# Kernel optimization log

Measured on AMD Instinct MI355X. Metric: run time of the kernel, lower is better.

## Reference

```python
import jax, jax.numpy as jnp
from jax import lax

D_MODEL = 2048
BATCH = 1
SEQ = 16384
DEPTH = 1

HEAD_DIM = 128
ROPE_THETA = 10000.0
Q_BLOCK = 128
LN_EPS = 1e-5
DEEPNORM_ALPHA = (2 * DEPTH) ** 0.25
DEEPNORM_BETA = (8 * DEPTH) ** -0.25
FFN_HIDDEN = 256 * ((8 * D_MODEL // 3 + 255) // 256)

NSA_HEADS = 8
NSA_KV_GROUPS = 2
NSA_HPG = NSA_HEADS // NSA_KV_GROUPS
CMP_BLOCK = 32
CMP_STRIDE = 16
CMP_HIDDEN = 2 * HEAD_DIM
SEL_BLOCK = 64
SEL_TOPK = 16
WIN = 512

DIL_PATTERNS = ((128, 1), (512, 4), (2048, 16))
N_DIL = len(DIL_PATTERNS)
DIL_HPG = 4
DIL_HEADS = N_DIL * DIL_HPG

NSA_Q_W = NSA_HEADS * HEAD_DIM
NSA_KV_W = NSA_KV_GROUPS * HEAD_DIM
NSA_GATE_W = NSA_HEADS * 3
DIL_W = DIL_HEADS * HEAD_DIM
IN_SIZES = (NSA_Q_W, NSA_KV_W, NSA_KV_W, NSA_KV_W, NSA_KV_W, NSA_KV_W, NSA_KV_W, NSA_GATE_W,
            DIL_W, DIL_W, DIL_W, D_MODEL, D_MODEL)
IN_WIDTH = sum(IN_SIZES)
BRANCH_A_W = NSA_HEADS * HEAD_DIM
BRANCH_B_W = DIL_HPG * HEAD_DIM


def _layer_norm(x, g, b):
    xf = x.astype(jnp.float32)
    mu = jnp.mean(xf, -1, keepdims=True)
    var = jnp.mean(jnp.square(xf - mu), -1, keepdims=True)
    y = (xf - mu) * lax.rsqrt(var + LN_EPS) * g.astype(jnp.float32) + b.astype(jnp.float32)
    return y.astype(x.dtype)


def _swiglu(x, w_gate, w_up, w_down):
    return (jax.nn.silu(x @ w_gate) * (x @ w_up)) @ w_down


def _rope(x):
    s = x.shape[-2]
    inv = ROPE_THETA ** (-jnp.arange(0, HEAD_DIM, 2, dtype=jnp.float32) / HEAD_DIM)
    ang = jnp.arange(s, dtype=jnp.float32)[:, None] * inv[None, :]
    cos, sin = jnp.cos(ang), jnp.sin(ang)
    x1, x2 = jnp.split(x.astype(jnp.float32), 2, axis=-1)
    return jnp.concatenate([x1 * cos - x2 * sin, x2 * cos + x1 * sin], -1).astype(x.dtype)


def _masked_softmax(s, mask):
    s = jnp.where(mask, s, -jnp.inf)
    m = jnp.max(s, -1, keepdims=True)
    m = jnp.where(jnp.isfinite(m), m, 0.0)
    e = jnp.exp(s - m)
    d = jnp.sum(e, -1, keepdims=True)
    return e / jnp.where(d > 0, d, 1.0)


def _compress(t, pos, w1, w2):
    s = t.shape[2]
    n_cmp = (s - CMP_BLOCK) // CMP_STRIDE + 1
    idx = jnp.arange(n_cmp)[:, None] * CMP_STRIDE + jnp.arange(CMP_BLOCK)[None, :]
    blk = t[:, :, idx] + pos.astype(t.dtype)
    blk = blk.reshape(blk.shape[:3] + (CMP_BLOCK * HEAD_DIM,))
    return jax.nn.gelu(blk @ w1) @ w2


def _nsa(q, k_cmp, v_cmp, k_slc, v_slc, k_win, v_win, gate_logits,
         ck_pos, ck_w1, ck_w2, cv_pos, cv_w1, cv_w2):
    b, _, s, _ = q.shape
    G, HPG, dh = NSA_KV_GROUPS, NSA_HPG, HEAD_DIM
    scale = dh ** -0.5
    q_plain = q.reshape(b, G, HPG, s, dh)
    q_rot = _rope(q).reshape(b, G, HPG, s, dh)
    kc = _compress(k_cmp, ck_pos, ck_w1, ck_w2)
    vc = _compress(v_cmp, cv_pos, cv_w1, cv_w2)
    n_cmp = kc.shape[2]
    n_sel = s // SEL_BLOCK
    top = min(SEL_TOPK, n_sel)
    cmp_end = jnp.arange(n_cmp) * CMP_STRIDE + CMP_BLOCK - 1
    c0 = jnp.arange(n_cmp) * CMP_STRIDE
    s0 = jnp.arange(n_sel) * SEL_BLOCK
    overlap = jnp.clip(jnp.minimum(c0[:, None] + CMP_BLOCK, s0[None, :] + SEL_BLOCK)
                       - jnp.maximum(c0[:, None], s0[None, :]), 0)
    cmp_to_sel = overlap.astype(jnp.float32) / CMP_STRIDE
    ks = _rope(k_slc).reshape(b, G, n_sel, SEL_BLOCK, dh)
    vs = v_slc.reshape(b, G, n_sel, SEL_BLOCK, dh)
    pad = ((0, 0), (0, 0), (WIN, 0), (0, 0))
    kw = jnp.pad(_rope(k_win), pad)
    vw = jnp.pad(v_win, pad)
    gates = jax.nn.sigmoid(gate_logits.astype(jnp.float32)).reshape(b, s, G, HPG, 3).transpose(0, 2, 3, 1, 4)
    bi = jnp.arange(b)[:, None, None, None]
    gi = jnp.arange(G)[None, :, None, None]
    blk_id = jnp.arange(n_sel)

    def block(i):
        start = i * Q_BLOCK
        t = start + jnp.arange(Q_BLOCK)
        qc = lax.dynamic_slice_in_dim(q_plain, start, Q_BLOCK, axis=3)
        qr = lax.dynamic_slice_in_dim(q_rot, start, Q_BLOCK, axis=3)
        sc = jnp.einsum('bghqd,bgnd->bghqn', qc, kc).astype(jnp.float32) * scale
        pc = _masked_softmax(sc, cmp_end[None, :] <= t[:, None])
        o_cmp = jnp.einsum('bghqn,bgnd->bghqd', pc.astype(vc.dtype), vc)
        imp = jnp.einsum('bghqn,nj->bgqj', pc, cmp_to_sel)
        cur = t // SEL_BLOCK
        valid = blk_id[None, :] <= cur[:, None]
        forced = (blk_id[None, :] == 0) | (blk_id[None, :] == cur[:, None]) | (blk_id[None, :] == cur[:, None] - 1)
        imp = jnp.where(valid, jnp.where(forced, jnp.inf, imp), -jnp.inf)
        _, top_idx = lax.top_k(imp, top)
        k_sel = ks[bi, gi, top_idx].reshape(b, G, Q_BLOCK, top * SEL_BLOCK, dh)
        v_sel = vs[bi, gi, top_idx].reshape(b, G, Q_BLOCK, top * SEL_BLOCK, dh)
        kpos = (top_idx[..., None] * SEL_BLOCK + jnp.arange(SEL_BLOCK)).reshape(b, G, Q_BLOCK, top * SEL_BLOCK)
        sel_mask = kpos <= t[:, None]
        ssl = jnp.einsum('bghqd,bgqkd->bghqk', qr, k_sel).astype(jnp.float32) * scale
        ps = _masked_softmax(ssl, sel_mask[:, :, None])
        o_slc = jnp.einsum('bghqk,bgqkd->bghqd', ps.astype(v_sel.dtype), v_sel)
        kwb = lax.dynamic_slice_in_dim(kw, start, Q_BLOCK + WIN, axis=2)
        vwb = lax.dynamic_slice_in_dim(vw, start, Q_BLOCK + WIN, axis=2)
        wpos = start - WIN + jnp.arange(Q_BLOCK + WIN)
        wmask = (wpos[None, :] >= 0) & (wpos[None, :] <= t[:, None]) & (wpos[None, :] > t[:, None] - WIN)
        sw = jnp.einsum('bghqd,bgkd->bghqk', qr, kwb).astype(jnp.float32) * scale
        pw = _masked_softmax(sw, wmask)
        o_win = jnp.einsum('bghqk,bgkd->bghqd', pw.astype(vwb.dtype), vwb)
        g = lax.dynamic_slice_in_dim(gates, start, Q_BLOCK, axis=3)
        o = g[..., 0:1] * o_cmp + g[..., 1:2] * o_slc + g[..., 2:3] * o_win
        return o.astype(q.dtype)

    out = lax.map(block, jnp.arange(s // Q_BLOCK))
    return out.transpose(1, 0, 4, 2, 3, 5).reshape(b, s, NSA_HEADS * dh)


def _dilated(q, k, v):
    b, _, s, dh = q.shape
    scale = dh ** -0.5
    qg = q.reshape(b, N_DIL, DIL_HPG, s, dh)
    kg = k.reshape(b, N_DIL, DIL_HPG, s, dh)
    vg = v.reshape(b, N_DIL, DIL_HPG, s, dh)

    def block(i):
        start = i * Q_BLOCK
        t = start + jnp.arange(Q_BLOCK)
        qb = lax.dynamic_slice_in_dim(qg, start, Q_BLOCK, axis=3)
        outs, lses = [], []
        for gidx, (win, dil) in enumerate(DIL_PATTERNS):
            n_keys = win // dil + 1
            kpos = t[:, None] - dil * jnp.arange(n_keys)[None, :]
            idx = jnp.maximum(kpos, 0)
            kk = kg[:, gidx][:, :, idx]
            vv = vg[:, gidx][:, :, idx]
            sc = jnp.einsum('bhqd,bhqkd->bhqk', qb[:, gidx], kk).astype(jnp.float32) * scale
            sc = jnp.where(kpos >= 0, sc, -jnp.inf)
            lse = jax.nn.logsumexp(sc, axis=-1)
            p = jnp.exp(sc - lse[..., None])
            outs.append(jnp.einsum('bhqk,bhqkd->bhqd', p.astype(vv.dtype), vv).astype(jnp.float32))
            lses.append(lse)
        w = jax.nn.softmax(jnp.stack(lses), axis=0)
        o = jnp.sum(w[..., None] * jnp.stack(outs), axis=0)
        return o.astype(q.dtype)

    out = lax.map(block, jnp.arange(s // Q_BLOCK))
    return out.transpose(1, 0, 3, 2, 4).reshape(b, s, DIL_HPG * dh)


def _mixer(h, w_in, ck_pos, ck_w1, ck_w2, cv_pos, cv_w1, cv_w2, w_branch_a, w_branch_b, w_o):
    b, s, _ = h.shape
    proj = h @ w_in
    points, acc = [], 0
    for size in IN_SIZES[:-1]:
        acc += size
        points.append(acc)
    (q_a, kc, vc, ksl, vsl, kwn, vwn, g_nsa, q_b, k_b, v_b, g_a, g_b) = jnp.split(proj, points, axis=-1)

    def heads(t, n):
        return t.reshape(b, s, n, HEAD_DIM).transpose(0, 2, 1, 3)

    y_a = _nsa(heads(q_a, NSA_HEADS), heads(kc, NSA_KV_GROUPS), heads(vc, NSA_KV_GROUPS),
               heads(ksl, NSA_KV_GROUPS), heads(vsl, NSA_KV_GROUPS), heads(kwn, NSA_KV_GROUPS),
               heads(vwn, NSA_KV_GROUPS), g_nsa, ck_pos, ck_w1, ck_w2, cv_pos, cv_w1, cv_w2) @ w_branch_a
    y_b = _dilated(_rope(heads(q_b, DIL_HEADS)), _rope(heads(k_b, DIL_HEADS)), heads(v_b, DIL_HEADS)) @ w_branch_b
    merged = jax.nn.sigmoid(g_a) * y_a + jax.nn.sigmoid(g_b) * y_b
    return merged @ w_o


def setup_inputs(seed: int = 0) -> dict:
    key = jax.random.key(seed)
    ks = jax.random.split(key, 26)
    L = DEPTH

    def nrm(k, shape, scale):
        return jax.random.normal(k, shape, jnp.float32) * scale

    def gain(k):
        return 1.0 + nrm(k, (L, D_MODEL), 0.02)

    return {
        "x": nrm(ks[0], (BATCH, SEQ, D_MODEL), 1.0),
        "ffn1_w_gate": nrm(ks[1], (L, D_MODEL, FFN_HIDDEN), D_MODEL ** -0.5),
        "ffn1_w_up": nrm(ks[2], (L, D_MODEL, FFN_HIDDEN), D_MODEL ** -0.5),
        "ffn1_w_down": nrm(ks[3], (L, FFN_HIDDEN, D_MODEL), DEEPNORM_BETA * FFN_HIDDEN ** -0.5),
        "ln_ffn1_g": gain(ks[4]),
        "ln_ffn1_b": nrm(ks[5], (L, D_MODEL), 0.02),
        "w_in": nrm(ks[6], (L, D_MODEL, IN_WIDTH), D_MODEL ** -0.5),
        "cmp_k_pos": nrm(ks[7], (L, CMP_BLOCK, HEAD_DIM), 0.1),
        "cmp_k_w1": nrm(ks[8], (L, CMP_BLOCK * HEAD_DIM, CMP_HIDDEN), (CMP_BLOCK * HEAD_DIM) ** -0.5),
        "cmp_k_w2": nrm(ks[9], (L, CMP_HIDDEN, HEAD_DIM), CMP_HIDDEN ** -0.5),
        "cmp_v_pos": nrm(ks[10], (L, CMP_BLOCK, HEAD_DIM), 0.1),
        "cmp_v_w1": nrm(ks[11], (L, CMP_BLOCK * HEAD_DIM, CMP_HIDDEN), (CMP_BLOCK * HEAD_DIM) ** -0.5),
        "cmp_v_w2": nrm(ks[12], (L, CMP_HIDDEN, HEAD_DIM), CMP_HIDDEN ** -0.5),
        "w_branch_a": nrm(ks[13], (L, BRANCH_A_W, D_MODEL), BRANCH_A_W ** -0.5),
        "w_branch_b": nrm(ks[14], (L, BRANCH_B_W, D_MODEL), BRANCH_B_W ** -0.5),
        "w_o": nrm(ks[15], (L, D_MODEL, D_MODEL), DEEPNORM_BETA * D_MODEL ** -0.5),
        "ln_mix_g": gain(ks[16]),
        "ln_mix_b": nrm(ks[17], (L, D_MODEL), 0.02),
        "ffn2_w_gate": nrm(ks[18], (L, D_MODEL, FFN_HIDDEN), D_MODEL ** -0.5),
        "ffn2_w_up": nrm(ks[19], (L, D_MODEL, FFN_HIDDEN), D_MODEL ** -0.5),
        "ffn2_w_down": nrm(ks[20], (L, FFN_HIDDEN, D_MODEL), DEEPNORM_BETA * FFN_HIDDEN ** -0.5),
        "ln_ffn2_g": gain(ks[21]),
        "ln_ffn2_b": nrm(ks[22], (L, D_MODEL), 0.02),
    }
# ... rest of the reference not shown
```

## Files before the change

### kernel.hip

```cpp
#include <hip/hip_runtime.h>
#include <hip/hip_cooperative_groups.h>
#include <cstdio>
#include <cstdint>
#include <cmath>
namespace cg = cooperative_groups;

#define LAS __attribute__((address_space(3)))
typedef unsigned short bf16_t;
typedef short bf16x8 __attribute__((ext_vector_type(8)));
typedef short s16x4 __attribute__((ext_vector_type(4)));
typedef float f32x4 __attribute__((ext_vector_type(4)));
typedef float f32x2 __attribute__((ext_vector_type(2)));
typedef unsigned u32x4 __attribute__((ext_vector_type(4)));
typedef unsigned u32x2 __attribute__((ext_vector_type(2)));

constexpr int S = 16384, DM = 2048, FF = 5632, NGU = 2 * FF, NWIN = 11520, WIN_SRC = 11288, PLD = 7168, NOLD = 1536;
constexpr float ALPHA = 1.189207115002721f;
constexpr float LN_EPS = 1e-5f;
constexpr float SL2 = 0.08838834764831845f * 1.4426950408889634f;
constexpr int PC_QA = 0, PC_KC = 1024, PC_VC = 1280, PC_KSL = 1536, PC_VSL = 1792, PC_KWN = 2048, PC_VWN = 2304, PC_QB = 2560, PC_KB = 4096, PC_VB = 5632;
constexpr size_t MiB = 1u << 20;
constexpr size_t WS_WAB = 1 * MiB, WS_WO = 13 * MiB, WS_CW1K = 21 * MiB, WS_CW1V = 23 * MiB, WS_CW2K = 25 * MiB, WS_CW2V = 25 * MiB + 65536, WS_CBIAS = 25 * MiB + 131072;
constexpr size_t WS_KC = 26 * MiB, WS_VC = 26 * MiB + 524288, WS_GN = 27 * MiB;
constexpr size_t WS_HF = 32 * MiB, WS_HB = 160 * MiB, WS_BIG = 224 * MiB;
constexpr size_t WS_GU = WS_BIG, WS_DN = WS_BIG + 44 * MiB, WS_ACT = WS_BIG + 66 * MiB;
constexpr size_t WS_PROJ = WS_BIG, WS_ROPE = WS_BIG + 224 * MiB;
constexpr size_t WS_WIN = 466 * MiB, WS_NSAOUT = 466 * MiB, WS_END = 514 * MiB;

constexpr int VROW = 272, VBUF_BYTES = 32 * VROW;
constexpr int IMP_LD = 260;
constexpr int OUT_OFF = VBUF_BYTES + 4 * IMP_LD * 4 + 256 + 512;
constexpr int WAVE_LDS = OUT_OFF + 4096;
constexpr int LDS_BYTES = 147456;

typedef __bf16 bf16x2_t __attribute__((ext_vector_type(2)));
__device__ __forceinline__ unsigned cvt_pk_bf16(float lo, float hi) { f32x2 v = {lo, hi}; bf16x2_t b = __builtin_convertvector(v, bf16x2_t); return __builtin_bit_cast(unsigned, b); }
__device__ __forceinline__ float bf2f(unsigned short b) { return __uint_as_float(((unsigned)b) << 16); }
__device__ __forceinline__ float bflo(unsigned w) { return __uint_as_float(w << 16); }
__device__ __forceinline__ float bfhi(unsigned w) { return __uint_as_float(w & 0xffff0000u); }
__device__ __forceinline__ float fsigmoid(float x) { return __builtin_amdgcn_rcpf(1.f + __expf(-x)); }
__device__ __forceinline__ float wave_sum(float v) {
#pragma unroll
    for (int o = 1; o < 64; o <<= 1) v += __shfl_xor(v, o);
    return v;
}
__device__ __forceinline__ u32x4 pack8(const f32x4 a, const f32x4 b) { u32x4 w; w.x = cvt_pk_bf16(a[0], a[1]); w.y = cvt_pk_bf16(a[2], a[3]); w.z = cvt_pk_bf16(b[0], b[1]); w.w = cvt_pk_bf16(b[2], b[3]); return w; }

namespace pg8 {
constexpr int BM = 256, BK = 64, HALF = 128, HTB = HALF * BK * 2, STAGE_BYTES = 8 * HTB, NXCD = 8, WGM = 8;
__host__ __device__ __forceinline__ int lds_byte(int r, int c) { const int st = (r >> 4) * 2 + (c >> 5), rr = r & 15, cc = c & 31, ob = rr * 64 + cc * 2; return st * 1024 + (ob ^ (((ob >> 9) & 1) << 5)); }
__host__ __device__ __forceinline__ void stage_rc(int b, int& R, int& C) { const int st = b / 1024, sb = b % 1024, swz = sb ^ (((sb >> 9) & 1) << 5); R = (st >> 1) * 16 + swz / 64; C = (st & 1) * 32 + (swz % 64) / 2; }
__host__ __device__ __forceinline__ int perm32(int rho) { const int n = rho >> 4, i = rho & 15; return 8 * (i >> 2) + 4 * n + (i & 3); }
struct Unit { int pm, pn; };
struct Gemm { const bf16_t* A; const bf16_t* Bt; int M, N, K, lda, ldb; };
struct StaticOrder {
    int nM, nN, nwg, G, c;
    __device__ void init(int M, int N, int G_, int c_) { nM = M / BM; nN = N / BM; nwg = nM * nN; G = G_; c = c_; }
    __device__ bool next(int i, Unit& u) const {
        const long L = (long)i * G + c; if (L >= nwg) return false;
        int wgid = (int)L; { const int q = nwg / NXCD, r = nwg % NXCD, xcd = wgid % NXCD, off = wgid / NXCD; wgid = (xcd < r ? xcd * (q + 1) : r * (q + 1) + (xcd - r) * q) + off; }
        const int nig = WGM * nN, gid = wgid / nig, fm = gid * WGM, gsz = (nM - fm) < WGM ? (nM - fm) : WGM;
        u.pm = fm + ((wgid % nig) % gsz); u.pn = (wgid % nig) / gsz; return true;
    }
};
typedef f32x4 Acc[2][2][4][2];

template <class Epi>
__device__ __forceinline__ void gemm_phase(LAS unsigned char* lds, const Gemm g, const StaticOrder& S_, const Epi& E) {
    const int tid = threadIdx.x, wid = __builtin_amdgcn_readfirstlane(tid >> 6), lane = tid & 63, wr = wid >> 2, wc = wid & 3, fr = lane & 15, fq = lane >> 4;
    const int K = g.K, nt = K / BK;
    unsigned voffA[2], voffB[2];
#pragma unroll
    for (int i = 0; i < 2; ++i) { int R, C; stage_rc(tid * 16 + i * 8192, R, C); const int Rb = Epi::PERM ? ((R & ~31) + perm32(R & 31)) : R;
        voffA[i] = (unsigned)(R * g.lda + C) * 2u; voffB[i] = (unsigned)(Rb * g.ldb + C) * 2u; }
    const size_t kstep = (size_t)(BK * 2);
    const size_t hstepA = (size_t)HALF * g.lda * 2, hstepB = (size_t)HALF * g.ldb * 2;
    const size_t tstepA = 2 * hstepA, tstepB = 2 * hstepB;
    const unsigned ldsw = (unsigned)wid * 1024u;
    const int aoff = lds_byte(wr * 64 + fr, fq * 8), boff = lds_byte(wc * 32 + fr, fq * 8);
#define PG8_SA(b, h) (((b) * 2 + (h)) * HTB)
#define PG8_SB(b, h) ((4 + (b) * 2 + (h)) * HTB)
#define PG8_STAGE(bufoff, gbase, voff) do { _Pragma("unroll") for (int _i = 0; _i < 2; ++_i) \
        __builtin_amdgcn_global_load_lds((const unsigned*)((const char*)(gbase) + (voff)[_i]), (LAS unsigned*)(lds + (bufoff) + ldsw + _i * 8192), 16, 0, 0); } while (0)
#define PG8_LDA(dst, b, h) do { _Pragma("unroll") for (int m = 0; m < 4; ++m) _Pragma("unroll") for (int k = 0; k < 2; ++k) dst[m][k] = *(const LAS bf16x8*)(lds + PG8_SA(b, h) + aoff + m * 2048 + k * 1024); } while (0)
#define PG8_LDB(dst, b, h) do { _Pragma("unroll") for (int n = 0; n < 2; ++n) _Pragma("unroll") for (int k = 0; k < 2; ++k) dst[n][k] = *(const LAS bf16x8*)(lds + PG8_SB(b, h) + boff + n * 2048 + k * 1024); } while (0)
#define PG8_MMA(ai, bj, At, Bt) do { __builtin_amdgcn_s_setprio(1); _Pragma("unroll") for (int m = 0; m < 4; ++m) _Pragma("unroll") for (int n = 0; n < 2; ++n) _Pragma("unroll") for (int k = 0; k < 2; ++k) \
        acc[ai][bj][m][n] = __builtin_amdgcn_mfma_f32_16x16x32_bf16(Bt[n][k], At[m][k], acc[ai][bj][m][n], 0, 0, 0); __builtin_amdgcn_s_setprio(0); } while (0)
#define PG8_WAIT_V(n) asm volatile("s_waitcnt vmcnt(" #n ")" ::: "memory")
#define PG8_WAIT_L(n) asm volatile("s_waitcnt lgkmcnt(" #n ")" ::: "memory")
#define PG8_BAR __builtin_amdgcn_s_barrier()
#define PG8_SCHED __builtin_amdgcn_sched_barrier(0)
    Unit cur, nxt; int ui = 0;
    if (!S_.next(0, cur)) return;
    Acc acc;
#pragma unroll
    for (int a = 0; a < 2; ++a)
#pragma unroll
        for (int b = 0; b < 2; ++b)
#pragma unroll
            for (int m = 0; m < 4; ++m)
#pragma unroll
                for (int n = 0; n < 2; ++n) acc[a][b][m][n] = (f32x4){0.f, 0.f, 0.f, 0.f};
    bf16x8 At[4][2], B0[2][2], B1[2][2];
    const char* cA = (const char*)g.A + (size_t)cur.pm * tstepA; const char* cB = (const char*)g.Bt + (size_t)cur.pn * tstepB;
    PG8_STAGE(PG8_SB(0, 0), cB, voffB); PG8_STAGE(PG8_SB(0, 1), cB + hstepB, voffB); PG8_STAGE(PG8_SA(0, 0), cA, voffA); PG8_STAGE(PG8_SA(0, 1), cA + hstepA, voffA);
    if (wr == 1) PG8_BAR;
    PG8_WAIT_V(2); PG8_BAR;
    PG8_STAGE(PG8_SB(1, 0), cB + kstep, voffB); PG8_STAGE(PG8_SA(1, 0), cA + kstep, voffA); PG8_STAGE(PG8_SB(1, 1), cB + hstepB + kstep, voffB);
    PG8_WAIT_V(6); PG8_BAR;
    for (;;) {
        const bool has_next = S_.next(ui + 1, nxt);
        const char* nA = has_next ? (const char*)g.A + (size_t)nxt.pm * tstepA : cA; const char* nB = has_next ? (const char*)g.Bt + (size_t)nxt.pn * tstepB : cB;
        for (int t = 0; t < nt; t += 2) {
            const bool last = (t == nt - 2);
            const char* a1 = cA + (size_t)(t + 1) * kstep;
            const char* a2 = last ? nA : cA + (size_t)(t + 2) * kstep; const char* b2 = last ? nB : cB + (size_t)(t + 2) * kstep;
// ... 220 lines not shown
#pragma unroll
        for (int s = 0; s < 4; ++s) kf[T][s] = *(const bf16x8*)(kp + 32 * s); }
}
__device__ __forceinline__ void load_v(u32x4 (&vr)[8], const bf16_t* __restrict__ Vb, int ld, int pos0, int dpos, int posmax, int l16, int kq) {
#pragma unroll
    for (int i = 0; i < 8; ++i) { const int p = clampi(pos0 + dpos * (4 * i + kq), 0, posmax); vr[i] = *(const u32x4*)(Vb + (size_t)p * ld + 8 * l16); }
}
__device__ __forceinline__ void store_v(const u32x4 (&vr)[8], LAS unsigned char* vbuf, int l16, int kq) {
#pragma unroll
    for (int i = 0; i < 8; ++i) *(LAS u32x4*)(vbuf + (4 * i + kq) * VROW + 16 * l16) = vr[i];
}
template <int MODE, bool SLC, class Desc>
__device__ __forceinline__ void attn_run(const bf16x8 (&qf)[4], const bf16_t* __restrict__ Kb, const bf16_t* __restrict__ Vb, int ld, int dpos, int posmax,
                                         const Desc& desc, int n, int lo_in, int hi, int qi, AState& st, LAS unsigned char* vbuf, int lane, LAS float* imp = nullptr) {
    if (n <= 0) return;
    const int l16 = lane & 15, kq = lane >> 4;
    u32x4 kr[8];
    int dcur = desc(0);
    load_v(kr, Kb, ld, SLC ? (dcur & 0xfffff) : dcur, dpos, posmax, l16, kq);
#pragma unroll 1
    for (int i = 0; i < n; ++i) {
        const int pos0 = SLC ? (dcur & 0xfffff) : dcur;
        const int lo = SLC ? ((((dcur >> 20) == qi) | ((dcur >> 20) == 4)) ? 0 : (1 << 30)) : lo_in;
        store_v(kr, vbuf, l16, kq);
        u32x4 vr[8];
        if (MODE != 1) load_v(vr, Vb, ld, pos0, dpos, posmax, l16, kq);
        bf16x8 kf[2][4];
#pragma unroll
        for (int T = 0; T < 2; ++T)
#pragma unroll
            for (int s = 0; s < 4; ++s) kf[T][s] = *(const LAS bf16x8*)(vbuf + (16 * T + l16) * VROW + 64 * s + 16 * kq);
        f32x4 sa[2] = {(f32x4){0.f, 0.f, 0.f, 0.f}, (f32x4){0.f, 0.f, 0.f, 0.f}};
#pragma unroll
        for (int T = 0; T < 2; ++T)
#pragma unroll
            for (int s = 0; s < 4; ++s) sa[T] = __builtin_amdgcn_mfma_f32_16x16x32_bf16(kf[T][s], qf[s], sa[T], 0, 0, 0);
        const int dnext = desc(i + 1 < n ? i + 1 : i);
        load_v(kr, Kb, ld, SLC ? (dnext & 0xfffff) : dnext, dpos, posmax, l16, kq);
        float sc[8]; bool vd[8]; float mx = -1e30f;
#pragma unroll
        for (int T = 0; T < 2; ++T)
#pragma unroll
            for (int r = 0; r < 4; ++r) { const int p = pos0 + dpos * (16 * T + 4 * kq + r); const bool v = (p >= lo) & (p <= hi); const float x = sa[T][r] * SL2;
                sc[4 * T + r] = x; vd[4 * T + r] = v; mx = v ? fmaxf(mx, x) : mx; }
        float p[8];
        if (MODE == 2) {
#pragma unroll
            for (int j = 0; j < 8; ++j) p[j] = vd[j] ? __builtin_amdgcn_exp2f(sc[j] - st.m) * st.l : 0.f;
#pragma unroll
            for (int T = 0; T < 2; ++T) {
                float x = 2.f * (p[4 * T] + p[4 * T + 1] + p[4 * T + 2]) + p[4 * T + 3], y = p[4 * T + 3];
                x += __shfl_xor(x, 1); x += __shfl_xor(x, 2); y += __shfl_xor(y, 1); y += __shfl_xor(y, 2);
                if ((l16 & 3) == 0) { const int a = (pos0 >> 2) + 4 * T + kq; LAS float* ip = imp + (l16 >> 2) * IMP_LD + a;
                    ip[0] += x;
                    asm volatile("s_waitcnt lgkmcnt(0)" ::: "memory");
                    ip[1] += y; }
                asm volatile("s_waitcnt lgkmcnt(0)" ::: "memory");
            }
        } else {
            if (__builtin_amdgcn_ballot_w64(mx > st.m + 40.f) != 0ull) {
                mx = fmaxf(mx, __shfl_xor(mx, 16)); mx = fmaxf(mx, __shfl_xor(mx, 32));
                const float mn = fmaxf(st.m, mx), alpha = __builtin_amdgcn_exp2f(st.m - mn); st.m = mn; st.l *= alpha;
                if (MODE == 0) {
#pragma unroll
                    for (int j = 0; j < 8; ++j) st.o[j] = st.o[j] * alpha;
                }
            }
            float ps = 0.f;
#pragma unroll
            for (int j = 0; j < 8; ++j) { p[j] = vd[j] ? __builtin_amdgcn_exp2f(sc[j] - st.m) : 0.f; ps += p[j]; }
            st.l += ps;
        }
        if (MODE != 1) {
            store_v(vr, vbuf, l16, kq);
            u32x4 pw; pw.x = cvt_pk_bf16(p[0], p[1]); pw.y = cvt_pk_bf16(p[2], p[3]); pw.z = cvt_pk_bf16(p[4], p[5]); pw.w = cvt_pk_bf16(p[6], p[7]);
            const bf16x8 pf = __builtin_bit_cast(bf16x8, pw);
            const unsigned addr = (unsigned)(uintptr_t)(vbuf) + (4 * kq + (l16 >> 2)) * VROW + (l16 & 3) * 8;
#pragma unroll
            for (int hf = 0; hf < 2; ++hf) {
                s16x4 a[8];
                asm volatile("s_waitcnt lgkmcnt(0)\n\t"
                             "ds_read_b64_tr_b16 %0, %8 offset:0\n\t"    "ds_read_b64_tr_b16 %1, %8 offset:32\n\t"
                             "ds_read_b64_tr_b16 %2, %8 offset:64\n\t"   "ds_read_b64_tr_b16 %3, %8 offset:96\n\t"
                             "ds_read_b64_tr_b16 %4, %8 offset:4352\n\t" "ds_read_b64_tr_b16 %5, %8 offset:4384\n\t"
                             "ds_read_b64_tr_b16 %6, %8 offset:4416\n\t" "ds_read_b64_tr_b16 %7, %8 offset:4448\n\t"
                             "s_waitcnt lgkmcnt(0)"
                             : "=&v"(a[0]), "=&v"(a[1]), "=&v"(a[2]), "=&v"(a[3]), "=&v"(a[4]), "=&v"(a[5]), "=&v"(a[6]), "=&v"(a[7])
                             : "v"(addr + 128 * hf) : "memory");
#pragma unroll
                for (int d4 = 0; d4 < 4; ++d4) { const int db = 4 * hf + d4;
                    bf16x8 af; af[0] = a[d4][0]; af[1] = a[d4][1]; af[2] = a[d4][2]; af[3] = a[d4][3]; af[4] = a[d4 + 4][0]; af[5] = a[d4 + 4][1]; af[6] = a[d4 + 4][2]; af[7] = a[d4 + 4][3];
                    st.o[db] = __builtin_amdgcn_mfma_f32_16x16x32_bf16(af, pf, st.o[db], 0, 0, 0); }
            }
        }
        dcur = dnext;
    }
}
__device__ __forceinline__ float quad_total(float v) { v += __shfl_xor(v, 16); v += __shfl_xor(v, 32); return v; }

__device__ __forceinline__ void dilated_unit(int unit, const bf16_t* proj, bf16_t* nsaout, LAS unsigned char* vbuf, int lane) {
    const int l16 = lane & 15, kq = lane >> 4;
    const int hg = unit & 3, r16 = (unit >> 2) & 15, ut = unit >> 6;
    const int t0 = r16 + 256 * ut, tc = t0 + 16 * l16;
    AState st; astate_init(st);
#pragma unroll 1
    for (int pt = 0; pt < 3; ++pt) {
        const int d = pt == 0 ? 1 : (pt == 1 ? 4 : 16), head = 4 * pt + hg;
        const bf16_t* qrow = proj + (size_t)tc * PLD + PC_QB + head * 128 + 8 * kq;
        bf16x8 qf[4];
#pragma unroll
        for (int s = 0; s < 4; ++s) qf[s] = *(const bf16x8*)(qrow + 32 * s);
        const int nk = 129 + 240 / d, nsteps = (nk + 31) >> 5;
        const int lo = tc - 128 * d < 0 ? 0 : tc - 128 * d, hi = tc;
        const int base = t0 - 128 * d;
        const int i0 = base < 0 ? (-base + d - 1) / (32 * d) : 0;
        auto desc = [&](int i) { return base + 32 * d * (i0 + i); };
        attn_run<0, false>(qf, proj + PC_KB + head * 128, proj + PC_VB + head * 128, PLD, d, S - 1, desc, nsteps - i0, lo, hi, 0, st, vbuf, lane);
    }
    const float lt = quad_total(st.l), inv = lt > 0.f ? 1.f / lt : 0.f;
    bf16_t* op = nsaout + (size_t)tc * NOLD + 1024 + hg * 128 + 4 * kq;
#pragma unroll
    for (int db = 0; db < 8; ++db) { const f32x4 o = st.o[db] * inv; u32x2 w; w.x = cvt_pk_bf16(o[0], o[1]); w.y = cvt_pk_bf16(o[2], o[3]); *(u32x2*)(op + 16 * db) = w; }
}

__device__ __forceinline__ void compress_unit(int unit, const bf16_t* proj, const bf16_t* w1t, const bf16_t* w2t, const float* bias, bf16_t* outc, LAS unsigned char* scr, int lane) {
    const int l16 = lane & 15, kq = lane >> 4;
    const int rt = unit & 63, g = (unit >> 6) & 1, kv = unit >> 7;
    const bf16_t* raw = proj + (kv ? PC_VC : PC_KC) + 128 * g;
    const int n = 16 * rt + l16;
    f32x4 acc[16];
#pragma unroll
    for (int i = 0; i < 16; ++i) acc[i] = (f32x4){0.f, 0.f, 0.f, 0.f};
#pragma unroll 2
    for (int s = 0; s < 128; ++s) {
        const int tok = clampi(16 * n + (s >> 2), 0, S - 1);
        const bf16x8 af = *(const bf16x8*)(raw + (size_t)tok * PLD + (s & 3) * 32 + 8 * kq);
#pragma unroll
        for (int ct = 0; ct < 16; ++ct) { const bf16x8 bfr = *(const bf16x8*)(w1t + (size_t)(16 * ct + l16) * 4096 + 32 * s + 8 * kq);
            acc[ct] = __builtin_amdgcn_mfma_f32_16x16x32_bf16(af, bfr, acc[ct], 0, 0, 0); }
    }
#pragma unroll
    for (int ct = 0; ct < 16; ++ct) { const float bb = bias[16 * ct + l16];
#pragma unroll
        for (int r = 0; r < 4; ++r) { const float x = acc[ct][r] + bb; const float u2 = 1.5957691216f * (x + 0.044715f * x * x * x); const float gl = x * fsigmoid(u2);
            *(LAS bf16_t*)(scr + (4 * kq + r) * 528 + (16 * ct + l16) * 2) = (bf16_t)(cvt_pk_bf16(gl, 0.f) & 0xffffu); } }
    asm volatile("s_waitcnt lgkmcnt(0)" ::: "memory");
    f32x4 o2[8];
#pragma unroll
    for (int i = 0; i < 8; ++i) o2[i] = (f32x4){0.f, 0.f, 0.f, 0.f};
#pragma unroll
    for (int s = 0; s < 8; ++s) {
        const bf16x8 af = *(const LAS bf16x8*)(scr + l16 * 528 + (32 * s + 8 * kq) * 2);
#pragma unroll
        for (int dt = 0; dt < 8; ++dt) { const bf16x8 bfr = *(const bf16x8*)(w2t + (size_t)(16 * dt + l16) * 256 + 32 * s + 8 * kq);
            o2[dt] = __builtin_amdgcn_mfma_f32_16x16x32_bf16(af, bfr, o2[dt], 0, 0, 0); }
    }
    asm volatile("s_waitcnt lgkmcnt(0)" ::: "memory");
#pragma unroll
    for (int dt = 0; dt < 8; ++dt)
#pragma unroll
        for (int r = 0; r < 4; ++r) { const int nn = 16 * rt + 4 * kq + r; if (nn < 1023) outc[((size_t)g * 1024 + nn) * 128 + 16 * dt + l16] = (bf16_t)(cvt_pk_bf16(o2[dt][r], 0.f) & 0xffffu); }
}

__device__ __forceinline__ void nsa_unit(int unit, const bf16_t* proj, const bf16_t* kc, const bf16_t* vc, const bf16_t* gn, const float* cs, const float* sn,
                                         bf16_t* nsaout, LAS unsigned char* wl, int lane) {
    const int l16 = lane & 15, kq = lane >> 4;
    const int g = unit & 1, tb = unit >> 1, t0 = 4 * tb, qi = l16 >> 2, h = l16 & 3, tc = t0 + qi, head = 4 * g + h;
    LAS unsigned char* vbuf = wl; LAS float* imp = (LAS float*)(wl + VBUF_BYTES); LAS int* sel = (LAS int*)(wl + VBUF_BYTES + 4 * IMP_LD * 4);
    bf16x8 qf[4];
    { const bf16_t* qrow = proj + (size_t)tc * PLD + PC_QA + head * 128 + 8 * kq;
#pragma unroll
        for (int s = 0; s < 4; ++s) qf[s] = *(const bf16x8*)(qrow + 32 * s); }
    LAS u32x2* outl = (LAS u32x2*)(wl + OUT_OFF) + lane;
    for (int i = lane; i < 4 * IMP_LD; i += 64) imp[i] = 0.f;
    const int hic = (tc - 31) >> 4;
    const int nkmax = ((t0 + 3 - 31) >> 4) + 1, nsc = nkmax > 0 ? (nkmax + 31) >> 5 : 0;
    const bf16_t* kcg = kc + (size_t)g * 1024 * 128; const bf16_t* vcg = vc + (size_t)g * 1024 * 128;
    AState st; astate_init(st);
    { auto desc = [&](int i) { return 32 * i; };
      attn_run<1, false>(qf, kcg, vcg, 128, 1, 1022, desc, nsc, 0, hic, 0, st, vbuf, lane);
      { const float lt = quad_total(st.l); st.l = lt > 0.f ? 1.f / lt : 0.f; }
      asm volatile("s_waitcnt lgkmcnt(0)" ::: "memory");
      attn_run<2, false>(qf, kcg, vcg, 128, 1, 1022, desc, nsc, 0, hic, 0, st, vbuf, lane, imp); }
    const float g0 = bf2f(gn[(size_t)tc * 32 + head * 3 + 0]);
#pragma unroll
    for (int i = 0; i < 8; ++i) { const f32x4 o = st.o[i] * g0; u32x2 w; w.x = cvt_pk_bf16(o[0], o[1]); w.y = cvt_pk_bf16(o[2], o[3]); outl[64 * i] = w; }
    asm volatile("s_waitcnt lgkmcnt(0)" ::: "memory");
#pragma unroll
    for (int s2 = 0; s2 < 2; ++s2) {
        const int d = 32 * s2 + 8 * kq; f32x4 c[2], sv[2];
        c[0] = *(const f32x4*)(cs + (size_t)tc * 64 + d); c[1] = *(const f32x4*)(cs + (size_t)tc * 64 + d + 4);
        sv[0] = *(const f32x4*)(sn + (size_t)tc * 64 + d); sv[1] = *(const f32x4*)(sn + (size_t)tc * 64 + d + 4);
        float o1[8], o2[8];
#pragma unroll
        for (int j = 0; j < 8; ++j) { const float x1 = bf2f((unsigned short)qf[s2][j]), x2 = bf2f((unsigned short)qf[s2 + 2][j]), cc = c[j >> 2][j & 3], ss = sv[j >> 2][j & 3];
            o1[j] = x1 * cc - x2 * ss; o2[j] = x2 * cc + x1 * ss; }
        u32x4 w1, w2; w1.x = cvt_pk_bf16(o1[0], o1[1]); w1.y = cvt_pk_bf16(o1[2], o1[3]); w1.z = cvt_pk_bf16(o1[4], o1[5]); w1.w = cvt_pk_bf16(o1[6], o1[7]);
        w2.x = cvt_pk_bf16(o2[0], o2[1]); w2.y = cvt_pk_bf16(o2[2], o2[3]); w2.z = cvt_pk_bf16(o2[4], o2[5]); w2.w = cvt_pk_bf16(o2[6], o2[7]);
        qf[s2] = __builtin_bit_cast(bf16x8, w1); qf[s2 + 2] = __builtin_bit_cast(bf16x8, w2);
    }
    unsigned key[4][4];
#pragma unroll
    for (int q = 0; q < 4; ++q) { const int cur = (t0 + q) >> 6; const f32x4 v = *(const LAS f32x4*)(imp + q * IMP_LD + 4 * lane);
#pragma unroll
        for (int i = 0; i < 4; ++i) { const int j = 4 * lane + i; const bool valid = j <= cur, forced = (j == 0) | (j == cur) | (j == cur - 1);
            const unsigned kb = forced ? 0xffffffu : ((__float_as_uint(fmaxf(v[i], 0.f)) >> 8) + 1u);
            key[q][i] = valid ? ((kb << 8) | (unsigned)(255 - j)) : 0u; } }
#pragma unroll 1
    for (int r = 0; r < 16; ++r) {
        unsigned mx[4];
#pragma unroll
        for (int q = 0; q < 4; ++q) { unsigned a = key[q][0] > key[q][1] ? key[q][0] : key[q][1], b = key[q][2] > key[q][3] ? key[q][2] : key[q][3]; mx[q] = a > b ? a : b; }
#pragma unroll
        for (int o = 1; o < 64; o <<= 1)
#pragma unroll
            for (int q = 0; q < 4; ++q) { const unsigned other = (unsigned)__shfl_xor((int)mx[q], o); mx[q] = other > mx[q] ? other : mx[q]; }
#pragma unroll
        for (int q = 0; q < 4; ++q) {
#pragma unroll
            for (int i = 0; i < 4; ++i) if (key[q][i] == mx[q]) key[q][i] = 0u;
            if (lane == 0) sel[q * 16 + r] = mx[q] ? (int)(255u - (mx[q] & 255u)) : -1;
        }
    }
    asm volatile("s_waitcnt lgkmcnt(0)" ::: "memory");
    LAS int* list = (LAS int*)(wl + VBUF_BYTES + 4 * IMP_LD * 4 + 256);
    int nslc;
    { const int b = sel[lane], q = lane >> 4, cur0 = t0 >> 6;
      const bool forced = (b == 0) | (b == cur0) | (b == cur0 - 1);
      const bool valid = (b >= 0) & !(forced & (q > 0)); const unsigned long long mask = __ballot(valid);
      const int idx = __popcll(mask & ((1ull << lane) - 1ull)); nslc = 2 * __popcll(mask);
      if (valid) { const int qc = forced ? 4 : q; list[2 * idx] = (64 * b) | (qc << 20); list[2 * idx + 1] = (64 * b + 32) | (qc << 20); } }
    asm volatile("s_waitcnt lgkmcnt(0)" ::: "memory");
    astate_init(st);
    { auto desc = [&](int i) { return __builtin_amdgcn_readfirstlane(list[i]); };
      attn_run<0, true>(qf, proj + PC_KSL + 128 * g, proj + PC_VSL + 128 * g, PLD, 1, S - 1, desc, nslc, 0, tc, qi, st, vbuf, lane); }
    { const float g1 = bf2f(gn[(size_t)tc * 32 + head * 3 + 1]); const float lt = quad_total(st.l), inv = (lt > 0.f ? 1.f / lt : 0.f) * g1;
#pragma unroll
        for (int i = 0; i < 8; ++i) { const f32x4 o = st.o[i] * inv; u32x2 w = outl[64 * i]; w.x = cvt_pk_bf16(bflo(w.x) + o[0], bfhi(w.x) + o[1]); w.y = cvt_pk_bf16(bflo(w.y) + o[2], bfhi(w.y) + o[3]); outl[64 * i] = w; } }
    astate_init(st);
    { const int lo = tc - 511 < 0 ? 0 : tc - 511; const int i0 = t0 < 511 ? (511 - t0) >> 5 : 0;
      auto desc = [&](int i) { return t0 - 511 + 32 * (i0 + i); };
      attn_run<0, false>(qf, proj + PC_KWN + 128 * g, proj + PC_VWN + 128 * g, PLD, 1, S - 1, desc, 17 - i0, lo, tc, 0, st, vbuf, lane); }
    { const float g2 = bf2f(gn[(size_t)tc * 32 + head * 3 + 2]); const float lt = quad_total(st.l), inv = (lt > 0.f ? 1.f / lt : 0.f) * g2;
#pragma unroll
        for (int i = 0; i < 8; ++i) { const f32x4 o = st.o[i] * inv; u32x2 w = outl[64 * i]; w.x = cvt_pk_bf16(bflo(w.x) + o[0], bfhi(w.x) + o[1]); w.y = cvt_pk_bf16(bflo(w.y) + o[2], bfhi(w.y) + o[3]); outl[64 * i] = w; } }
    bf16_t* op = nsaout + (size_t)tc * NOLD + head * 128 + 4 * kq;
#pragma unroll
    for (int db = 0; db < 8; ++db) *(u32x2*)(op + 16 * db) = outl[64 * db];
}

struct Params { const float* in[23]; float* out; unsigned char* ws; float inv_freq[64]; };

__global__ void __launch_bounds__(512, 2) fwd_megakernel(Params P) {
    extern __shared__ __attribute__((aligned(16))) unsigned char lds_raw[];
    LAS unsigned char* lds = (LAS unsigned char*)lds_raw;
    cg::grid_group grid = cg::this_grid();
#define PHASE_WS unsigned long long wsv_ = (unsigned long long)P.ws; asm volatile("" : "+s"(wsv_)); unsigned char* ws = (unsigned char*)(__attribute__((address_space(1))) unsigned char*)wsv_; int tid = threadIdx.x; asm volatile("" : "+v"(tid)); \
    const int lane = tid & 63, wave = __builtin_amdgcn_readfirstlane(tid >> 6), G = gridDim.x, gw = blockIdx.x * 8 + wave, ngw = G * 8; \
    const size_t gtid = (size_t)blockIdx.x * 512 + tid, gthreads = (size_t)G * 512; \
    LAS unsigned char* wl = lds + wave * WAVE_LDS; LAS float* scr = (LAS float*)wl; (void)lane; (void)gw; (void)ngw; (void)gtid; (void)gthreads; (void)wl; (void)scr
#define WAB ((bf16_t*)(ws + WS_WAB))
#define WO ((bf16_t*)(ws + WS_WO))
#define CW1K ((bf16_t*)(ws + WS_CW1K))
#define CW1V ((bf16_t*)(ws + WS_CW1V))
#define CW2K ((bf16_t*)(ws + WS_CW2K))
#define CW2V ((bf16_t*)(ws + WS_CW2V))
#define CBIAS ((float*)(ws + WS_CBIAS))
#define KC ((bf16_t*)(ws + WS_KC))
#define VC ((bf16_t*)(ws + WS_VC))
#define GN ((bf16_t*)(ws + WS_GN))
#define HF ((float*)(ws + WS_HF))
#define HB ((bf16_t*)(ws + WS_HB))
#define GU ((bf16_t*)(ws + WS_GU))
#define DN ((bf16_t*)(ws + WS_DN))
#define ACT ((bf16_t*)(ws + WS_ACT))
#define PROJ ((bf16_t*)(ws + WS_PROJ))
#define RCOS ((float*)(ws + WS_ROPE))
#define RSIN ((float*)(ws + WS_ROPE) + (size_t)S * 64)
#define WINT ((bf16_t*)(ws + WS_WIN))
#define NSAOUT ((bf16_t*)(ws + WS_NSAOUT))
#define SIGG ((bf16_t*)P.out)
    pg8::StaticOrder SO;
#define GRID_SYNC() do { asm volatile("s_waitcnt vmcnt(0) lgkmcnt(0)" ::: "memory"); grid.sync(); \
        if (__builtin_amdgcn_readfirstlane(threadIdx.x >> 6) == 0) { __builtin_amdgcn_fence(__ATOMIC_ACQUIRE, "agent"); asm volatile("s_waitcnt vmcnt(0)" ::: "memory"); } \
        __syncthreads(); } while (0)

    { PHASE_WS;
        conv_ffn(P.in[1], P.in[2], P.in[3], GU, DN, scr, gw, ngw, lane);
        for (int it = gw; it < 32 * 360; it += ngw) { const int kb = it / 360, nb = it % 360, dr = nb * 32; const int sc = win_src_col(dr);
            tr_item(P.in[6], WIN_SRC, kb * 64, sc < 0 ? 0 : sc, sc < 0 ? 0 : (dr == 11264 ? 24 : 32), WINT, DM, dr, kb * 64, scr, lane); }
        for (int it = gw; it < 16 * 64; it += ngw) { const int kb = it / 64, nb = it % 64; tr_item(P.in[13], DM, kb * 64, nb * 32, 32, WAB, 1024, nb * 32, kb * 64, scr, lane); }
        for (int it = gw; it < 8 * 64; it += ngw) { const int kb = it / 64, nb = it % 64; tr_item(P.in[14], DM, kb * 64, nb * 32, 32, WAB + (size_t)DM * 1024, 512, nb * 32, kb * 64, scr, lane); }
        for (int it = gw; it < 32 * 64; it += ngw) { const int kb = it / 64, nb = it % 64; tr_item(P.in[15], DM, kb * 64, nb * 32, 32, WO, DM, nb * 32, kb * 64, scr, lane); }
        for (int it = gw; it < 2 * 64 * 8; it += ngw) { const int w = it / 512, r = it % 512, kb = r / 8, nb = r % 8; tr_item(w ? P.in[11] : P.in[8], 256, kb * 64, nb * 32, 32, w ? CW1V : CW1K, 4096, nb * 32, kb * 64, scr, lane); }
        for (int it = gw; it < 2 * 4 * 4; it += ngw) { const int w = it / 16, r = it % 16, kb = r / 4, nb = r % 4; tr_item(w ? P.in[12] : P.in[9], 128, kb * 64, nb * 32, 32, w ? CW2V : CW2K, 256, nb * 32, kb * 64, scr, lane); }
        { const float* x = P.in[0];
            for (size_t i = gtid; i < (size_t)S * DM / 8; i += gthreads) { const f32x4 a = *(const f32x4*)(x + 8 * i), b = *(const f32x4*)(x + 8 * i + 4); *(u32x4*)(HB + 8 * i) = pack8(a, b); } }
        for (int o = gw; o < 512; o += ngw) { const int w = o >> 8, c = o & 255; const float* pos = w ? P.in[10] : P.in[7]; const float* w1 = w ? P.in[11] : P.in[8];
            float s = 0.f; for (int kk = lane; kk < 4096; kk += 64) s += pos[kk] * w1[(size_t)kk * 256 + c];
            s = wave_sum(s); if (lane == 0) CBIAS[o] = s; }
    }
    GRID_SYNC();
    { PHASE_WS; pg8::Gemm g{HB, GU, S, NGU, DM, DM, DM}; SO.init(S, NGU, G, (int)blockIdx.x); EpiSwiglu E{ACT}; pg8::gemm_phase(lds, g, SO, E); }
    GRID_SYNC();
    { PHASE_WS; pg8::Gemm g{ACT, DN, S, DM, FF, FF, FF}; SO.init(S, DM, G, (int)blockIdx.x); EpiResF32 E{P.in[0], HF, ALPHA, 0.5f}; pg8::gemm_phase(lds, g, SO, E); }
    GRID_SYNC();
    { PHASE_WS;
        ln_rows(HF, HF, HB, P.in[4], P.in[5], gw, ngw, lane);
        for (size_t i = gtid; i < (size_t)S * 64; i += gthreads) { const int t = (int)(i >> 6), j = (int)(i & 63); const float ang = (float)t * P.inv_freq[j]; RCOS[i] = cosf(ang); RSIN[i] = sinf(ang); }
    }
    GRID_SYNC();
    { PHASE_WS; pg8::Gemm g{HB, WINT, S, NWIN, DM, DM, DM}; SO.init(S, NWIN, G, (int)blockIdx.x); EpiWin E{PROJ, SIGG, GN, RCOS, RSIN}; pg8::gemm_phase(lds, g, SO, E); }
    GRID_SYNC();
    { PHASE_WS;
        if (wave == 0) { for (int u = blockIdx.x; u < 256; u += G) { const int kv = u >> 7; compress_unit(u, PROJ, kv ? CW1V : CW1K, kv ? CW2V : CW2K, CBIAS + 256 * kv, kv ? VC : KC, wl, lane); } }
        else { for (int u = blockIdx.x * 7 + (wave - 1); u < 4096; u += G * 7) dilated_unit(u, PROJ, NSAOUT, wl, lane); }
    }
    GRID_SYNC();
    { PHASE_WS;
      if ((G & 7) == 0) {
          const int bx = blockIdx.x, x = bx & 7, g = x & 1, wj = ((bx >> 3) * 4 + (x >> 1)) * 8 + wave, nwj = (G >> 1) * 8;
          for (int tb = wj; tb < 4096; tb += nwj) nsa_unit(2 * tb + g, PROJ, KC, VC, GN, RCOS, RSIN, NSAOUT, wl, lane);
      } else { for (int u = gw; u < 8192; u += ngw) nsa_unit(u, PROJ, KC, VC, GN, RCOS, RSIN, NSAOUT, wl, lane); } }
    GRID_SYNC();
    { PHASE_WS; SO.init(S, DM, G, (int)blockIdx.x);
      { pg8::Gemm g{NSAOUT, WAB, S, DM, 1024, NOLD, 1024}; EpiGate<true> E{SIGG, HB}; pg8::gemm_phase(lds, g, SO, E); }
      { pg8::Gemm g{NSAOUT + 1024, WAB + (size_t)DM * 1024, S, DM, 512, NOLD, 512}; EpiGate<false> E{SIGG + 2048, HB}; pg8::gemm_phase(lds, g, SO, E); } }
    GRID_SYNC();
    { PHASE_WS; pg8::Gemm g{HB, WO, S, DM, DM, DM, DM}; SO.init(S, DM, G, (int)blockIdx.x); EpiResF32 E{HF, HF, ALPHA, 1.0f}; pg8::gemm_phase(lds, g, SO, E); }
    GRID_SYNC();
    { PHASE_WS;
        ln_rows(HF, HF, HB, P.in[16], P.in[17], gw, ngw, lane);
        conv_ffn(P.in[18], P.in[19], P.in[20], GU, DN, scr, gw, ngw, lane);
    }
    GRID_SYNC();
    { PHASE_WS; pg8::Gemm g{HB, GU, S, NGU, DM, DM, DM}; SO.init(S, NGU, G, (int)blockIdx.x); EpiSwiglu E{ACT}; pg8::gemm_phase(lds, g, SO, E); }
    GRID_SYNC();
    { PHASE_WS; pg8::Gemm g{ACT, DN, S, DM, FF, FF, FF}; SO.init(S, DM, G, (int)blockIdx.x); EpiResF32 E{HF, P.out, ALPHA, 0.5f}; pg8::gemm_phase(lds, g, SO, E); }
    GRID_SYNC();
    { PHASE_WS; (void)ws; ln_rows(P.out, P.out, nullptr, P.in[21], P.in[22], gw, ngw, lane); }
}

extern "C" void kernel_launch(void* const* d_in, const int* in_sizes, int n_in, void* d_out, int out_size, void* d_ws, size_t ws_size, hipStream_t stream) {
    static int grid = 0;
    if (grid == 0) {
        if (n_in != 23 || out_size != S * DM || ws_size < WS_END) { fprintf(stderr, "kernel_launch: unexpected shapes (n_in %d out %d ws %zu, need %zu)\n", n_in, out_size, ws_size, (size_t)WS_END); grid = -1; return; }
        int dev = 0, cus = 0, per_cu = 0;
        hipGetDevice(&dev); hipDeviceGetAttribute(&cus, hipDeviceAttributeMultiprocessorCount, dev);
        if (hipFuncSetAttribute((const void*)fwd_megakernel, hipFuncAttributeMaxDynamicSharedMemorySize, LDS_BYTES) != hipSuccess) { fprintf(stderr, "kernel_launch: hipFuncSetAttribute failed\n"); grid = -1; return; }
        if (hipOccupancyMaxActiveBlocksPerMultiprocessor(&per_cu, (const void*)fwd_megakernel, 512, LDS_BYTES) != hipSuccess || per_cu < 1) { fprintf(stderr, "kernel_launch: occupancy query failed (%d)\n", per_cu); (void)hipGetLastError(); per_cu = 1; }
        grid = cus * per_cu;
    }
    if (grid < 0) return;
    Params p{};
    for (int i = 0; i < 23; ++i) p.in[i] = (const float*)d_in[i];
    p.out = (float*)d_out; p.ws = (unsigned char*)d_ws;
    for (int i = 0; i < 64; ++i) p.inv_freq[i] = (float)pow(10000.0, -(double)i / 64.0);
    void* args[] = {&p};
    hipError_t e = hipLaunchCooperativeKernel((const void*)fwd_megakernel, dim3(grid), dim3(512), args, LDS_BYTES, stream);
    if (e != hipSuccess) fprintf(stderr, "kernel_launch: cooperative launch failed: %s (grid %d)\n", hipGetErrorString(e), grid);
}
```

Before: 5.000 ms.

## Replace cooperative grid sync with hierarchical per-XCD atomic barrier and pad V rows

Replaces most cooperative-groups grid.sync calls with a custom two-level barrier: blocks first meet on a counter for their XCD, then one representative per XCD meets on a global counter, with spin-sleep waits and a timeout escape. The aim is to cut the cost of the many grid-wide phase barriers in the megakernel by keeping most atomic traffic local to each XCD. Barrier words sit at the start of the workspace and are zeroed with a memset before each launch. Separately, the V staging row pitch in LDS grows from 272 to 288 bytes, with the transpose-read offsets updated to match, which changes the LDS bank mapping; the timeout path risks silently breaking the barrier if a spin ever exceeds its cap.

```diff
diff --git a/kernel.hip b/kernel.hip
--- a/kernel.hip
+++ b/kernel.hip
@@ -27,11 +27,12 @@
 constexpr size_t WS_PROJ = WS_BIG, WS_ROPE = WS_BIG + 224 * MiB;
 constexpr size_t WS_WIN = 466 * MiB, WS_NSAOUT = 466 * MiB, WS_END = 514 * MiB;
 
-constexpr int VROW = 272, VBUF_BYTES = 32 * VROW;
+constexpr int VROW = 288, VBUF_BYTES = 32 * VROW;
 constexpr int IMP_LD = 260;
 constexpr int OUT_OFF = VBUF_BYTES + 4 * IMP_LD * 4 + 256 + 512;
 constexpr int WAVE_LDS = OUT_OFF + 4096;
 constexpr int LDS_BYTES = 147456;
+static_assert(8 * WAVE_LDS + 16 <= LDS_BYTES && 131072 <= LDS_BYTES, "LDS map");
 
 typedef __bf16 bf16x2_t __attribute__((ext_vector_type(2)));
 __device__ __forceinline__ unsigned cvt_pk_bf16(float lo, float hi) { f32x2 v = {lo, hi}; bf16x2_t b = __builtin_convertvector(v, bf16x2_t); return __builtin_bit_cast(unsigned, b); }
@@ -418,8 +419,8 @@
                 asm volatile("s_waitcnt lgkmcnt(0)\n\t"
                              "ds_read_b64_tr_b16 %0, %8 offset:0\n\t"    "ds_read_b64_tr_b16 %1, %8 offset:32\n\t"
                              "ds_read_b64_tr_b16 %2, %8 offset:64\n\t"   "ds_read_b64_tr_b16 %3, %8 offset:96\n\t"
-                             "ds_read_b64_tr_b16 %4, %8 offset:4352\n\t" "ds_read_b64_tr_b16 %5, %8 offset:4384\n\t"
-                             "ds_read_b64_tr_b16 %6, %8 offset:4416\n\t" "ds_read_b64_tr_b16 %7, %8 offset:4448\n\t"
+                             "ds_read_b64_tr_b16 %4, %8 offset:4608\n\t" "ds_read_b64_tr_b16 %5, %8 offset:4640\n\t"
+                             "ds_read_b64_tr_b16 %6, %8 offset:4672\n\t" "ds_read_b64_tr_b16 %7, %8 offset:4704\n\t"
                              "s_waitcnt lgkmcnt(0)"
                              : "=&v"(a[0]), "=&v"(a[1]), "=&v"(a[2]), "=&v"(a[3]), "=&v"(a[4]), "=&v"(a[5]), "=&v"(a[6]), "=&v"(a[7])
                              : "v"(addr + 128 * hf) : "memory");
@@ -583,6 +584,68 @@
     bf16_t* op = nsaout + (size_t)tc * NOLD + head * 128 + 4 * kq;
 #pragma unroll
     for (int db = 0; db < 8; ++db) *(u32x2*)(op + 16 * db) = outl[64 * db];
+}
+
+
+#define XB_TMO      128
+#define XB_XCNT(j)  (256  + 64 * (j))
+#define XB_XSUB(j)  (1280 + 64 * (j))
+#define XB_XGEN(j)  (2304 + 64 * (j))
+#define XB_TOP      3328
+#define XB_TOPGEN   3392
+#define XCD_BAR_WORDS 3456
+#define XB_SPIN_CAP (1u << 18)
+__device__ __forceinline__ unsigned xb_ld(unsigned* p)              { return __hip_atomic_load(p, __ATOMIC_RELAXED, __HIP_MEMORY_SCOPE_AGENT); }
+__device__ __forceinline__ unsigned xb_add(unsigned* p, unsigned v) { return __hip_atomic_fetch_add(p, v, __ATOMIC_RELAXED, __HIP_MEMORY_SCOPE_AGENT); }
+__device__ __forceinline__ unsigned xb_xcc_id() { return (unsigned)__builtin_amdgcn_s_getreg((3 << 11) | 20) & 0xFu; }
+#define XB_SPIN(cond, bar) do { unsigned _sp = 0; while (cond) { __builtin_amdgcn_s_sleep(1); \
+    if ((++_sp & 255u) == 0u) { if (xb_ld(&(bar)[XB_TMO])) break; if (_sp > XB_SPIN_CAP) { atomicAdd(&(bar)[XB_TMO], 1u); break; } } } } while (0)
+struct XcdBarrier { unsigned* bar; unsigned x; volatile LAS unsigned* st; };
+__device__ __forceinline__ XcdBarrier xcd_barrier_post(unsigned* bar, volatile LAS unsigned* st) {
+    XcdBarrier b; b.bar = bar; b.x = xb_xcc_id(); b.st = st;
+    if (threadIdx.x == 0) (void)xb_add(&bar[XB_XCNT(b.x)], 1u);
+    return b;
+}
+__device__ __forceinline__ void xcd_barrier_complete(unsigned* bar, unsigned x, unsigned& nloc, unsigned& nx) {
+    const unsigned G = gridDim.x * gridDim.y * gridDim.z;
+    unsigned sum, cnt, mine, sp = 0u;
+    for (;;) {
+        sum = 0u; cnt = 0u; mine = 0u;
+#pragma unroll
+        for (unsigned j = 0; j < 16; ++j) { const unsigned c = xb_ld(&bar[XB_XCNT(j)]); sum += c; cnt += (c > 0u) ? 1u : 0u; mine = (j == x) ? c : mine; }
+        if (sum == G) break;
+        __builtin_amdgcn_s_sleep(1);
+        if ((++sp & 255u) == 0u) { if (xb_ld(&bar[XB_TMO])) break; if (sp > XB_SPIN_CAP) { atomicAdd(&bar[XB_TMO], 1u); break; } }
+    }
+    nloc = mine > 0u ? mine : 1u; nx = cnt > 0u ? cnt : 1u;
+}
+__device__ __forceinline__ void xcd_barrier(const XcdBarrier& b) {
+    asm volatile("s_waitcnt vmcnt(0)" ::: "memory");
+    __syncthreads();
+    if (threadIdx.x == 0) {
+        unsigned* bar = b.bar;
+        __builtin_amdgcn_s_waitcnt(0);
+        unsigned nloc = b.st[0], nx = b.st[1];
+        if (nloc == 0u) { xcd_barrier_complete(bar, b.x, nloc, nx); b.st[0] = nloc; b.st[1] = nx; }
+        const unsigned old = xb_add(&bar[XB_XSUB(b.x)], 1u);
+        const unsigned gen = old / nloc;
+        if (old + 1u == (gen + 1u) * nloc) {
+            __builtin_amdgcn_fence(__ATOMIC_RELEASE, "agent");
+            asm volatile("s_waitcnt vmcnt(0)" ::: "memory");
+            const unsigned og = xb_add(&bar[XB_TOP], 1u);
+            const unsigned tg = og / nx;
+            if (og + 1u == (tg + 1u) * nx) xb_add(&bar[XB_TOPGEN], 1u);
+            else XB_SPIN(xb_ld(&bar[XB_TOPGEN]) == tg, bar);
+            __builtin_amdgcn_fence(__ATOMIC_ACQUIRE, "agent");
+            xb_add(&bar[XB_XGEN(b.x)], 1u);
+            asm volatile("s_waitcnt vmcnt(0)" ::: "memory");
+        } else {
+            XB_SPIN(xb_ld(&bar[XB_XGEN(b.x)]) == gen, bar);
+            __builtin_amdgcn_fence(__ATOMIC_ACQUIRE, "agent");
+            asm volatile("s_waitcnt vmcnt(0)" ::: "memory");
+        }
+    }
+    __syncthreads();
 }
 
 struct Params { const float* in[23]; float* out; unsigned char* ws; float inv_freq[64]; };
@@ -617,9 +680,14 @@
 #define NSAOUT ((bf16_t*)(ws + WS_NSAOUT))
 #define SIGG ((bf16_t*)P.out)
     pg8::StaticOrder SO;
-#define GRID_SYNC() do { asm volatile("s_waitcnt vmcnt(0) lgkmcnt(0)" ::: "memory"); grid.sync(); \
+#define CG_SYNC() do { asm volatile("s_waitcnt vmcnt(0) lgkmcnt(0)" ::: "memory"); grid.sync(); \
         if (__builtin_amdgcn_readfirstlane(threadIdx.x >> 6) == 0) { __builtin_amdgcn_fence(__ATOMIC_ACQUIRE, "agent"); asm volatile("s_waitcnt vmcnt(0)" ::: "memory"); } \
         __syncthreads(); } while (0)
+    volatile LAS unsigned* xst = (volatile LAS unsigned*)(lds + 8 * WAVE_LDS);
+    if (threadIdx.x < 2) xst[threadIdx.x] = 0u;
+    __syncthreads();
+    const XcdBarrier xbar = xcd_barrier_post((unsigned*)P.ws, xst);
+#define GRID_SYNC() do { asm volatile("s_waitcnt vmcnt(0) lgkmcnt(0)" ::: "memory"); xcd_barrier(xbar); } while (0)
 
     { PHASE_WS;
         conv_ffn(P.in[1], P.in[2], P.in[3], GU, DN, scr, gw, ngw, lane);
@@ -636,7 +704,7 @@
             float s = 0.f; for (int kk = lane; kk < 4096; kk += 64) s += pos[kk] * w1[(size_t)kk * 256 + c];
             s = wave_sum(s); if (lane == 0) CBIAS[o] = s; }
     }
-    GRID_SYNC();
+    CG_SYNC();
     { PHASE_WS; pg8::Gemm g{HB, GU, S, NGU, DM, DM, DM}; SO.init(S, NGU, G, (int)blockIdx.x); EpiSwiglu E{ACT}; pg8::gemm_phase(lds, g, SO, E); }
     GRID_SYNC();
     { PHASE_WS; pg8::Gemm g{ACT, DN, S, DM, FF, FF, FF}; SO.init(S, DM, G, (int)blockIdx.x); EpiResF32 E{P.in[0], HF, ALPHA, 0.5f}; pg8::gemm_phase(lds, g, SO, E); }
@@ -688,6 +756,7 @@
         grid = cus * per_cu;
     }
     if (grid < 0) return;
+    if (hipMemsetAsync(d_ws, 0, 16384, stream) != hipSuccess) { fprintf(stderr, "kernel_launch: memset of the barrier words failed\n"); return; }
     Params p{};
     for (int i = 0; i < 23; ++i) p.in[i] = (const float*)d_in[i];
     p.out = (float*)d_out; p.ws = (unsigned char*)d_ws;
```

Result: faster. 4.829 ms (-3.4%).
